# Kernel optimization log

Hardware: AMD Instinct MI355X
Metric: run time of the kernel (lower is better)

Reference implementation:

```python
import jax, jax.numpy as jnp
from jax import lax

D_MODEL = 1024
BATCH = 2
SEQ = 8192
DEPTH = 4

HEAD_DIM = 128
N_Q_HEADS = 8
N_KV_HEADS = 2
Q_PER_KV = N_Q_HEADS // N_KV_HEADS
ATTN_WIDTH = N_Q_HEADS * HEAD_DIM
KV_WIDTH = N_KV_HEADS * HEAD_DIM
WINDOW = 128
BLOCK = 128
ROPE_THETA = 10000.0

D_RNN = D_MODEL
N_RNN_BLOCKS = 8
RNN_BLOCK_W = D_RNN // N_RNN_BLOCKS
CONV_W = 4
LRU_C = 8.0

N_IN = ATTN_WIDTH + 2 * KV_WIDTH + 2 * D_RNN + 2 * D_MODEL
SPLITS = [ATTN_WIDTH,
          ATTN_WIDTH + KV_WIDTH,
          ATTN_WIDTH + 2 * KV_WIDTH,
          ATTN_WIDTH + 2 * KV_WIDTH + D_RNN,
          ATTN_WIDTH + 2 * KV_WIDTH + 2 * D_RNN,
          ATTN_WIDTH + 2 * KV_WIDTH + 2 * D_RNN + D_MODEL]

N_GROUPS = 4
EXPERTS_PER_GROUP = 8
N_EXPERTS = N_GROUPS * EXPERTS_PER_GROUP
TOP_K = 2
D_EXPERT = 512
MOE_BLOCK = 128

ALPHA = (2 * DEPTH) ** 0.25
BETA = (8 * DEPTH) ** -0.25
LN_EPS = 1e-5


def layer_norm(x, g, b):
    xf = x.astype(jnp.float32)
    mu = xf.mean(-1, keepdims=True)
    var = jnp.square(xf - mu).mean(-1, keepdims=True)
    y = (xf - mu) * lax.rsqrt(var + LN_EPS) * g.astype(jnp.float32) + b.astype(jnp.float32)
    return y.astype(x.dtype)


def rope(t):
    S = t.shape[1]
    inv = ROPE_THETA ** (-jnp.arange(0, HEAD_DIM, 2, dtype=jnp.float32) / HEAD_DIM)
    ang = jnp.arange(S, dtype=jnp.float32)[:, None] * inv[None, :]
    cos = jnp.cos(ang)[None, :, None, :]
    sin = jnp.sin(ang)[None, :, None, :]
    tf = t.astype(jnp.float32)
    t1, t2 = tf[..., : HEAD_DIM // 2], tf[..., HEAD_DIM // 2:]
    return jnp.concatenate([t1 * cos - t2 * sin, t2 * cos + t1 * sin], axis=-1).astype(t.dtype)


def window_attention(q, k, v, sink):
    B, S = q.shape[0], q.shape[1]
    nb = S // BLOCK
    qb = q.reshape(B, nb, BLOCK, N_KV_HEADS, Q_PER_KV, HEAD_DIM)

    def neighbours(t):
        tp = jnp.pad(t, ((0, 0), (BLOCK, BLOCK), (0, 0), (0, 0)))
        tp = tp.reshape(B, nb + 2, BLOCK, N_KV_HEADS, HEAD_DIM)
        return jnp.concatenate([tp[:, :-2], tp[:, 1:-1], tp[:, 2:]], axis=2)

    kw, vw = neighbours(k), neighbours(v)
    s = jnp.einsum('bnqhgd,bnkhd->bnhgqk', qb, kw,
                   preferred_element_type=jnp.float32) * (HEAD_DIM ** -0.5)
    qi = jnp.arange(BLOCK)[:, None]
    kj = jnp.arange(3 * BLOCK)[None, :]
    rel = kj - BLOCK - qi
    kpos = jnp.arange(nb)[:, None, None] * BLOCK + kj[None] - BLOCK
    mask = (jnp.abs(rel) <= WINDOW)[None] & (kpos >= 0) & (kpos < S)
    s = jnp.where(mask[None, :, None, None], s, -1e30)
    sk = sink.astype(jnp.float32).reshape(1, 1, N_KV_HEADS, Q_PER_KV, 1, 1)
    m = jnp.maximum(s.max(-1, keepdims=True), sk)
    p = jnp.exp(s - m)
    denom = p.sum(-1, keepdims=True) + jnp.exp(sk - m)
    p = (p / denom).astype(v.dtype)
    o = jnp.einsum('bnhgqk,bnkhd->bnqhgd', p, vw)
    return o.reshape(B, S, ATTN_WIDTH)


def centred_conv(x, w, b):
    S = x.shape[1]
    left = CONV_W // 2
    xp = jnp.pad(x, ((0, 0), (left, CONV_W - 1 - left), (0, 0)))
    y = xp[:, 0:S] * w[0]
    for tap in range(1, CONV_W):
        y = y + xp[:, tap:tap + S] * w[tap]
    return y + b


def block_diag(x, w, b):
    B, S = x.shape[0], x.shape[1]
    y = jnp.einsum('bsnc,ncd->bsnd', x.reshape(B, S, N_RNN_BLOCKS, RNN_BLOCK_W), w)
    return y.reshape(B, S, D_RNN) + b


def linear_scan(a, u):
    def comb(left, right):
        a1, b1 = left
        a2, b2 = right
        return a1 * a2, a2 * b1 + b2
    _, h = lax.associative_scan(comb, (a, u), axis=1)
    return h


def rg_lru(xc, w_r, b_r, w_i, b_i, lam, reverse):
    r = jax.nn.sigmoid(block_diag(xc, w_r, b_r).astype(jnp.float32))
    i = jax.nn.sigmoid(block_diag(xc, w_i, b_i).astype(jnp.float32))
    log_a = -LRU_C * r * jax.nn.softplus(-lam.astype(jnp.float32))
    a = jnp.exp(log_a)
    mult = jnp.sqrt(-jnp.expm1(2.0 * log_a))
    u = xc.astype(jnp.float32) * i * mult
    if reverse:
        h = jnp.flip(linear_scan(jnp.flip(a, 1), jnp.flip(u, 1)), 1)
    else:
        h = linear_scan(a, u)
    return h


def mixer(x, w_in, w_sink, w_conv, b_conv, w_rec_gate, b_rec_gate, w_in_gate, b_in_gate,
          lru_lambda, w_attn_o, w_rnn_o, w_out):
    B, S = x.shape[0], x.shape[1]
    z = x @ w_in
    q, k, v, xr, yr, ga, gr = jnp.split(z, SPLITS, axis=-1)
    q = rope(q.reshape(B, S, N_Q_HEADS, HEAD_DIM))
    k = rope(k.reshape(B, S, N_KV_HEADS, HEAD_DIM))
    v = v.reshape(B, S, N_KV_HEADS, HEAD_DIM)
    y_attn = window_attention(q, k, v, w_sink) @ w_attn_o

    xc = centred_conv(xr, w_conv, b_conv)
    h = (rg_lru(xc, w_rec_gate[0], b_rec_gate[0], w_in_gate[0], b_in_gate[0], lru_lambda[0], False)
         + rg_lru(xc, w_rec_gate[1], b_rec_gate[1], w_in_gate[1], b_in_gate[1], lru_lambda[1], True))
    y_rnn = (h.astype(x.dtype) * jax.nn.gelu(yr, approximate=True)) @ w_rnn_o

    merged = jax.nn.sigmoid(ga) * y_attn + jax.nn.sigmoid(gr) * y_rnn
    return merged @ w_out


def hier_moe(x, w_rg, b_rg, w_re, b_re, w_g, w_u, w_d):
    B, S, D = x.shape
    T = B * S
    xt = x.reshape(T, D)
    g_prob = jax.nn.softmax((xt @ w_rg + b_rg).astype(jnp.float32), axis=-1)
    g_val, g_idx = lax.top_k(g_prob, 1)
    e_logits = (xt @ w_re + b_re).astype(jnp.float32).reshape(T, N_GROUPS, EXPERTS_PER_GROUP)
    e_in_group = jnp.take_along_axis(e_logits, g_idx[:, :, None], axis=1)[:, 0]
    top_l, top_i = lax.top_k(e_in_group, TOP_K)
    gate = jax.nn.softmax(top_l, axis=-1) * g_val

    eid = (g_idx * EXPERTS_PER_GROUP + top_i).reshape(-1)
    tok = jnp.repeat(jnp.arange(T, dtype=jnp.int32), TOP_K)
    wt = gate.reshape(-1).astype(x.dtype)
    n_assign = T * TOP_K
    order = jnp.argsort(eid)
    se = eid[order]
    counts = jnp.bincount(eid, length=N_EXPERTS)
    starts = jnp.cumsum(counts) - counts
    pcounts = (counts + MOE_BLOCK - 1) // MOE_BLOCK * MOE_BLOCK
    pends = jnp.cumsum(pcounts)
    pstarts = pends - pcounts
    dest = pstarts[se] + jnp.arange(n_assign, dtype=jnp.int32) - starts[se]
    n_blocks = -(-n_assign // MOE_BLOCK) + N_EXPERTS
    n_rows = n_blocks * MOE_BLOCK
    buf_tok = jnp.full((n_rows,), T, jnp.int32).at[dest].set(tok[order])
    buf_w = jnp.zeros((n_rows,), x.dtype).at[dest].set(wt[order])
    block_e = jnp.minimum(jnp.searchsorted(pends, jnp.arange(n_blocks) * MOE_BLOCK, side='right'),
                          N_EXPERTS - 1)
    x_pad = jnp.concatenate([xt, jnp.zeros((1, D), xt.dtype)], axis=0)
    xb = x_pad[buf_tok].reshape(n_blocks, MOE_BLOCK, D)

    def expert_block(args):
        xblk, e = args
        hid = jax.nn.silu(xblk @ w_g[e]) * (xblk @ w_u[e])
        return hid @ w_d[e]

    yb = lax.map(expert_block, (xb, block_e)).reshape(n_rows, D) * buf_w[:, None]
    out = jnp.zeros((T + 1, D), x.dtype).at[buf_tok].add(yb)[:T]
    return out.reshape(B, S, D)


def setup_inputs(seed: int = 0) -> dict:
    key = jax.random.key(seed)
    ks = jax.random.split(key, 24)
    f32 = jnp.float32

    def nrm(k, shape, scale):
        return jax.random.normal(k, shape, f32) * scale

    x = nrm(ks[0], (BATCH, SEQ, D_MODEL), 1.0)
    col_scale = jnp.concatenate([jnp.ones((ATTN_WIDTH + KV_WIDTH,), f32),
                                 jnp.full((KV_WIDTH,), BETA, f32),
                                 jnp.ones((2 * D_RNN + 2 * D_MODEL,), f32)])
    w_in = nrm(ks[1], (DEPTH, D_MODEL, N_IN), D_MODEL ** -0.5) * col_scale
    w_sink = nrm(ks[2], (DEPTH, N_Q_HEADS), 0.5)
    w_conv = nrm(ks[3], (DEPTH, CONV_W, D_RNN), CONV_W ** -0.5)
    b_conv = nrm(ks[4], (DEPTH, D_RNN), 0.02)
    w_rec_gate = nrm(ks[5], (DEPTH, 2, N_RNN_BLOCKS, RNN_BLOCK_W, RNN_BLOCK_W), RNN_BLOCK_W ** -0.5)
    b_rec_gate = nrm(ks[6], (DEPTH, 2, D_RNN), 0.02)
    w_in_gate = nrm(ks[7], (DEPTH, 2, N_RNN_BLOCKS, RNN_BLOCK_W, RNN_BLOCK_W), RNN_BLOCK_W ** -0.5)
    b_in_gate = nrm(ks[8], (DEPTH, 2, D_RNN), 0.02)
    u = jax.random.uniform(ks[9], (DEPTH, 2, D_RNN), f32, 0.9, 0.999)
    s = u ** (1.0 / LRU_C)
    lru_lambda = jnp.log(s) - jnp.log1p(-s)
    w_attn_o = nrm(ks[10], (DEPTH, ATTN_WIDTH, D_MODEL), ATTN_WIDTH ** -0.5 * BETA)
    w_rnn_o = nrm(ks[11], (DEPTH, D_RNN, D_MODEL), D_RNN ** -0.5 * BETA)
    w_out = nrm(ks[12], (DEPTH, D_MODEL, D_MODEL), D_MODEL ** -0.5 * BETA)
    ln_g = 1.0 + nrm(ks[13], (DEPTH, 2, D_MODEL), 0.02)
    ln_b = nrm(ks[14], (DEPTH, 2, D_MODEL), 0.02)
    w_router_group = nrm(ks[15], (DEPTH, D_MODEL, N_GROUPS), D_MODEL ** -0.5)
    b_router_group = nrm(ks[16], (DEPTH, N_GROUPS), 0.01)
    w_router_expert = nrm(ks[17], (DEPTH, D_MODEL, N_EXPERTS), D_MODEL ** -0.5)
    b_router_expert = nrm(ks[18], (DEPTH, N_EXPERTS), 0.01)
    w_exp_gate = nrm(ks[19], (DEPTH, N_EXPERTS, D_MODEL, D_EXPERT), D_MODEL ** -0.5)
    w_exp_up = nrm(ks[20], (DEPTH, N_EXPERTS, D_MODEL, D_EXPERT), D_MODEL ** -0.5 * BETA)
    w_exp_down = nrm(ks[21], (DEPTH, N_EXPERTS, D_EXPERT, D_MODEL), D_EXPERT ** -0.5 * BETA)
    return {"x": x, "w_in": w_in, "w_sink": w_sink, "w_conv": w_conv, "b_conv": b_conv,
            "w_rec_gate": w_rec_gate, "b_rec_gate": b_rec_gate,
            "w_in_gate": w_in_gate, "b_in_gate": b_in_gate, "lru_lambda": lru_lambda,
            "w_attn_o": w_attn_o, "w_rnn_o": w_rnn_o, "w_out": w_out,
            "ln_g": ln_g, "ln_b": ln_b,
            "w_router_group": w_router_group, "b_router_group": b_router_group,
            "w_router_expert": w_router_expert, "b_router_expert": b_router_expert,
            "w_exp_gate": w_exp_gate, "w_exp_up": w_exp_up, "w_exp_down": w_exp_down}


def reference(x, w_in, w_sink, w_conv, b_conv, w_rec_gate, b_rec_gate, w_in_gate, b_in_gate,
              lru_lambda, w_attn_o, w_rnn_o, w_out, ln_g, ln_b,
              w_router_group, b_router_group, w_router_expert, b_router_expert,
              w_exp_gate, w_exp_up, w_exp_down):
    for l in range(DEPTH):
        mix = mixer(x, w_in[l], w_sink[l], w_conv[l], b_conv[l], w_rec_gate[l], b_rec_gate[l],
                    w_in_gate[l], b_in_gate[l], lru_lambda[l], w_attn_o[l], w_rnn_o[l], w_out[l])
        x = layer_norm(ALPHA * x + mix, ln_g[l, 0], ln_b[l, 0])
        ffn = hier_moe(x, w_router_group[l], b_router_group[l], w_router_expert[l], b_router_expert[l],
                       w_exp_gate[l], w_exp_up[l], w_exp_down[l])
        x = layer_norm(ALPHA * x + ffn, ln_g[l, 1], ln_b[l, 1])
    return x
```

## Files before the change

kernel.hip:

```cpp
#include <hip/hip_runtime.h>
#include <hip/hip_bf16.h>
#include <cstdio>
#include <cstdint>

#ifndef MK_ONE_LAUNCH
#define MK_ONE_LAUNCH 1
#endif
#ifndef EN_ATTN
#define EN_ATTN 1
#endif
#ifndef EN_RNN
#define EN_RNN 1
#endif
#ifndef EN_MOE
#define EN_MOE 1
#endif

constexpr int DM = 1024, NBATCH = 2, SEQ = 8192, TOK = NBATCH * SEQ, DEPTH = 4;
constexpr int HD = 128, NQH = 8, NKVH = 2, KVW = NKVH * HD, WIN = 128;
constexpr int NIN = 5632;
constexpr int NEXP = 32, DEXP = 512, MOE_ROWS_MAX = 40960, MOE_TILES_MAX = 160;
constexpr float ALPHA = 1.6817928305074292f;
constexpr float LN_EPS = 1e-5f;
constexpr int CHUNK = 128, NCHUNK = SEQ / CHUNK;
// ... 647 lines not shown
    const int c = lane & 7;
#pragma unroll
    for (int j = 0; j < 4; ++j) { const int n = (lane >> 3) + 8 * j; const LAS float* s = scr + (8 * c) * 33 + n;
        v4u o; o.x = pk2(s[0 * 33], s[1 * 33]); o.y = pk2(s[2 * 33], s[3 * 33]); o.z = pk2(s[4 * 33], s[5 * 33]); o.w = pk2(s[6 * 33], s[7 * 33]);
        *(v4u*)(WT + (size_t)dest_row<MAP>(n0 + n, aux) * K + k0 + 8 * c) = o; }
    LDS_WAIT(); asm volatile("" ::: "memory");
}
struct Ptrs {
    const float* in[22]; float* out; unsigned char* ws;
};
__device__ __forceinline__ void p0_prologue(const Ptrs& P, LAS unsigned char* lds, int vcu, int G, int wave, int lane) {
    LAS float* scr = (LAS float*)(lds + wave * 16384);
    const int gw = vcu * NWAVES + wave, NGW = G * NWAVES;
    bf16raw* WIN = (bf16raw*)(P.ws + WS_WIN); bf16raw* WAO = (bf16raw*)(P.ws + WS_WAO); bf16raw* WRO = (bf16raw*)(P.ws + WS_WRO); bf16raw* WOUT = (bf16raw*)(P.ws + WS_WOUT);
    bf16raw* WG = (bf16raw*)(P.ws + WS_WG); bf16raw* WGU = (bf16raw*)(P.ws + WS_WGU); bf16raw* WD = (bf16raw*)(P.ws + WS_WD);
    constexpr int I_IN = 16 * (NIN / 32);
    constexpr int I_SQ = 16 * 32;
    constexpr int I_G = 2 * 4;
    constexpr int I_E = 16 * 16;
    constexpr int N_IN = DEPTH * I_IN, N_SQ = DEPTH * I_SQ, N_G = DEPTH * 16 * I_G, N_E = DEPTH * NEXP * I_E;
    constexpr int NITEMS = N_IN + 3 * N_SQ + 2 * N_G + 3 * N_E;
    for (int it = gw; it < NITEMS; it += NGW) {
        int r = it;
        if (r < N_IN) { const int l = r / I_IN; p0_transpose_item<1>(P.in[1] + (size_t)l * DM * NIN, DM, NIN, WIN + (size_t)l * NIN * DM, 0, scr, r % I_IN, lane); continue; } r -= N_IN;
        if (r < N_SQ) { const int l = r / I_SQ; p0_transpose_item<0>(P.in[10] + (size_t)l * DM * DM, DM, DM, WAO + (size_t)l * DM * DM, 0, scr, r % I_SQ, lane); continue; } r -= N_SQ;
        if (r < N_SQ) { const int l = r / I_SQ; p0_transpose_item<0>(P.in[11] + (size_t)l * DM * DM, DM, DM, WRO + (size_t)l * DM * DM, 0, scr, r % I_SQ, lane); continue; } r -= N_SQ;
        if (r < N_SQ) { const int l = r / I_SQ; p0_transpose_item<0>(P.in[12] + (size_t)l * DM * DM, DM, DM, WOUT + (size_t)l * DM * DM, 0, scr, r % I_SQ, lane); continue; } r -= N_SQ;
        if (r < 2 * N_G) { const int gate = r / N_G; r -= gate * N_G; const int mat = r / I_G;
            const int l = mat >> 4, dir = (mat >> 3) & 1, n = mat & 7;
            p0_transpose_item<0>(P.in[gate ? 7 : 5] + (size_t)mat * 16384, 128, 128, WG + ((size_t)((l * 2 + dir) * 2 + gate) * 8 + n) * 16384, 0, scr, r % I_G, lane, -1.4426950408889634f); continue; }     r -= 2 * N_G;
        if (r < 2 * N_E) { const int s = r / N_E; r -= s * N_E; const int le = r / I_E;
            p0_transpose_item<2>(P.in[s ? 20 : 19] + (size_t)le * DM * DEXP, DM, DEXP, WGU + (size_t)le * 1024 * DM, s, scr, r % I_E, lane); continue; } r -= 2 * N_E;
        { const int le = r / I_E; p0_transpose_item<0>(P.in[21] + (size_t)le * DEXP * DM, DEXP, DM, WD + (size_t)le * DM * DEXP, 0, scr, r % I_E, lane); }
    }
    const int gt = gw * 64 + lane, NGT = NGW * 64;
    float* rc = (float*)(P.ws + WS_RCOS); float* rs = (float*)(P.ws + WS_RSIN);
    for (int i = gt; i < SEQ * 64; i += NGT) { const int t = i >> 6, f = i & 63;
        const float inv = (float)pow(10000.0, -(double)f / 64.0); const float ang = (float)t * inv;
        rc[i] = (float)cos((double)ang); rs[i] = (float)sin((double)ang); }
    float* sp = (float*)(P.ws + WS_SP);
    for (int i = gt; i < DEPTH * 2 * 1024; i += NGT) { const double lam = (double)P.in[9][i]; sp[i] = (float)(8.0 * log1p(exp(-lam))); }
    float* wr = (float*)(P.ws + WS_WR);
    for (int i = gt; i < DEPTH * 36 * 1024; i += NGT) { const int l = i / (36 * 1024), o = (i / 1024) % 36, k = i & 1023;
        wr[i] = o < 4 ? P.in[15][((size_t)l * 1024 + k) * 4 + o] : P.in[17][((size_t)l * 1024 + k) * 32 + (o - 4)]; }
    bf16raw* XB = (bf16raw*)(P.ws + WS_XB);
    for (int i = gt; i < TOK * DM / 8; i += NGT) { const f32x4 a = *(const f32x4*)(P.in[0] + (size_t)i * 8), b = *(const f32x4*)(P.in[0] + (size_t)i * 8 + 4);
        v4u o; o.x = pk2(a[0], a[1]); o.y = pk2(a[2], a[3]); o.z = pk2(b[0], b[1]); o.w = pk2(b[2], b[3]); *(v4u*)(XB + (size_t)i * 8) = o; }
}

constexpr int XC_LD = 272;
constexpr int SCAN_XC = 0, SCAN_OUT = 128 * XC_LD, OUT_LD = 528;
typedef float f32x4s __attribute__((ext_vector_type(4)));
__device__ __forceinline__ int xc_off(int row, int chunk) { return row * XC_LD + (((chunk + 4 * (row >> 4)) & 15) << 4); }
template <bool PASS2>
__device__ __forceinline__ void scan_unit(const Ptrs& P, LAS unsigned char* lds, int l, int b, int ch, int n, int tid, int wave, int lane) {
    const bf16raw* XR = (const bf16raw*)(P.ws + WS_XR);
    const int t0 = ch * CHUNK;
    const int col = lane & 15, q = lane >> 4, dcol = 16 * wave + col, gc = n * 128 + dcol;
    const f32x2* SUMM = (const f32x2*)(P.ws + WS_SUMM);
    f32x2 sm[2][16];
    if (PASS2) {
#pragma unroll
        for (int dir = 0; dir < 2; ++dir) {
            const int nlist = dir == 0 ? ch : (NCHUNK - 1 - ch), lo = (q * nlist) >> 2, hi = ((q + 1) * nlist) >> 2;
#pragma unroll
            for (int i = 0; i < 16; ++i) { const int idx = lo + i; const int ic = idx < NCHUNK ? idx : NCHUNK - 1; const int c2 = dir == 0 ? ic : (NCHUNK - 1 - ic);
                const f32x2 s = SUMM[((size_t)((b * 2 + dir) * NCHUNK + c2)) * 1024 + gc];
                sm[dir][i] = idx < hi ? s : (f32x2){1.f, 0.f}; }
        }
    }
    {
        const int cg = tid & 15, tl = tid >> 4, c0 = n * 128 + cg * 8;
        float xv[7][8];
#pragma unroll
        for (int i = 0; i < 7; ++i) { const int t = t0 + 4 * tl - 2 + i; const int tc = t < 0 ? 0 : (t >= SEQ ? SEQ - 1 : t);
            v4u raw = *(const v4u*)(XR + ((size_t)(b * SEQ + tc)) * 1024 + c0);
            if (t != tc) raw = (v4u){0u, 0u, 0u, 0u};
            xv[i][0] = bflo(raw.x); xv[i][1] = bfhi(raw.x); xv[i][2] = bflo(raw.y); xv[i][3] = bfhi(raw.y); xv[i][4] = bflo(raw.z); xv[i][5] = bfhi(raw.z); xv[i][6] = bflo(raw.w); xv[i][7] = bfhi(raw.w); }
        const float* wc = P.in[3] + (size_t)l * 4 * 1024 + c0; const float* bc = P.in[4] + (size_t)l * 1024 + c0;
        float w[4][8], bb[8];
#pragma unroll
        for (int tap = 0; tap < 4; ++tap) { const f32x4 a = *(const f32x4*)(wc + tap * 1024), c = *(const f32x4*)(wc + tap * 1024 + 4);
            w[tap][0] = a[0]; w[tap][1] = a[1]; w[tap][2] = a[2]; w[tap][3] = a[3]; w[tap][4] = c[0]; w[tap][5] = c[1]; w[tap][6] = c[2]; w[tap][7] = c[3]; }
        { const f32x4 a = *(const f32x4*)bc, c = *(const f32x4*)(bc + 4); bb[0] = a[0]; bb[1] = a[1]; bb[2] = a[2]; bb[3] = a[3]; bb[4] = c[0]; bb[5] = c[1]; bb[6] = c[2]; bb[7] = c[3]; }
#pragma unroll
        for (int j = 0; j < 4; ++j) { float o[8];
#pragma unroll
            for (int e = 0; e < 8; ++e) o[e] = bb[e] + w[0][e] * xv[j][e] + w[1][e] * xv[j + 1][e] + w[2][e] * xv[j + 2][e] + w[3][e] * xv[j + 3][e];
            v4u pk; pk.x = pk2(o[0], o[1]); pk.y = pk2(o[2], o[3]); pk.z = pk2(o[4], o[5]); pk.w = pk2(o[6], o[7]);
            *(LAS v4u*)(lds + SCAN_XC + xc_off(4 * tl + j, cg)) = pk; }
    }
    __syncthreads();
    const bf16raw* WG = (const bf16raw*)(P.ws + WS_WG);
    bf16x8 Bf[2][2][4];
    float br[2], bi[2], nsp2[2];
#pragma unroll
    for (int dir = 0; dir < 2; ++dir) {
#pragma unroll
        for (int gate = 0; gate < 2; ++gate)
#pragma unroll
            for (int ks = 0; ks < 4; ++ks) Bf[dir][gate][ks] = *(const bf16x8*)(WG + (((size_t)((l * 2 + dir) * 2 + gate) * 8 + n) * 128 + dcol) * 128 + 32 * ks + 8 * q);
        br[dir] = -1.4426950408889634f * P.in[6][(size_t)(l * 2 + dir) * 1024 + gc]; bi[dir] = -1.4426950408889634f * P.in[8][(size_t)(l * 2 + dir) * 1024 + gc];
        nsp2[dir] = -1.4426950408889634f * ((const float*)(P.ws + WS_SP))[(size_t)(l * 2 + dir) * 1024 + gc];
    }
    bf16x8 Bsel;
    { const int jt = 16 * (wave & 1) + col - 8 * q; v4u w;
      w.x = (jt == 0 ? 0x3F80u : 0u) | (jt == 1 ? 0x3F800000u : 0u); w.y = (jt == 2 ? 0x3F80u : 0u) | (jt == 3 ? 0x3F800000u : 0u);
      w.z = (jt == 4 ? 0x3F80u : 0u) | (jt == 5 ? 0x3F800000u : 0u); w.w = (jt == 6 ? 0x3F80u : 0u) | (jt == 7 ? 0x3F800000u : 0u);
      Bsel = __builtin_bit_cast(bf16x8, w); }
    const int wsel = wave >> 1;
#pragma unroll
    for (int dir = 0; dir < 2; ++dir) {
        float carry = 0.f, atot = 1.f;
        if (PASS2) {
            float A = 1.f, H = 0.f;
#pragma unroll
            for (int i = 0; i < 16; ++i) { H = sm[dir][i].x * H + sm[dir][i].y; A = A * sm[dir][i].x; }
#pragma unroll
            for (int k = 0; k < 4; ++k) { const float Ak = __shfl(A, col + 16 * k), Hk = __shfl(H, col + 16 * k); carry = Ak * carry + Hk; }
        }
#pragma unroll 1
        for (int hh = 0; hh < 2; ++hh) {
            const int tb = 64 * (dir == 0 ? hh : 1 - hh);
            float e1[16], e2[16], xq[16];
#pragma unroll
            for (int i = 0; i < 4; ++i) {
                const int row = tb + 16 * (col >> 2) + 4 * i + (col & 3);
                f32x4s accr = {br[dir], br[dir], br[dir], br[dir]}, acci = {bi[dir], bi[dir], bi[dir], bi[dir]}, accx = {0.f, 0.f, 0.f, 0.f};
#pragma unroll
                for (int ks = 0; ks < 4; ++ks) { const bf16x8 a = *(const LAS bf16x8*)(lds + SCAN_XC + xc_off(row, 4 * ks + q));
                    accr = __builtin_amdgcn_mfma_f32_16x16x32_bf16(a, Bf[dir][0][ks], accr, 0, 0, 0);
                    acci = __builtin_amdgcn_mfma_f32_16x16x32_bf16(a, Bf[dir][1][ks], acci, 0, 0, 0); }
                { const bf16x8 a = *(const LAS bf16x8*)(lds + SCAN_XC + xc_off(row, 4 * wsel + q)); accx = __builtin_amdgcn_mfma_f32_16x16x32_bf16(a, Bsel, accx, 0, 0, 0); }
#pragma unroll
                for (int j = 0; j < 4; ++j) { e1[4 * i + j] = accr[j]; e2[4 * i + j] = acci[j]; xq[4 * i + j] = accx[j]; }
            }
            float av[16], uv[16];
#pragma unroll
            for (int t = 0; t < 16; ++t) { e1[t] = __builtin_amdgcn_exp2f(e1[t]); e2[t] = __builtin_amdgcn_exp2f(e2[t]); }
#pragma unroll
            for (int t = 0; t < 16; ++t) { e1[t] = __builtin_amdgcn_rcpf(1.f + e1[t]); e2[t] = __builtin_amdgcn_rcpf(1.f + e2[t]); }
#pragma unroll
            for (int t = 0; t < 16; ++t) av[t] = __builtin_amdgcn_exp2f(nsp2[dir] * e1[t]);
#pragma unroll
            for (int t = 0; t < 16; ++t) uv[t] = xq[t] * e2[t] * __builtin_amdgcn_sqrtf(__builtin_fmaf(-av[t], av[t], 1.f));
            float Pc[16], Sc[16];
            if (dir == 0) { Pc[0] = av[0]; Sc[0] = uv[0];
#pragma unroll
                for (int t = 1; t < 16; ++t) { Pc[t] = Pc[t - 1] * av[t]; Sc[t] = av[t] * Sc[t - 1] + uv[t]; } }
            else { Pc[15] = av[15]; Sc[15] = uv[15];
#pragma unroll
                for (int t = 14; t >= 0; --t) { Pc[t] = Pc[t + 1] * av[t]; Sc[t] = av[t] * Sc[t + 1] + uv[t]; } }
            const float Pa = dir == 0 ? Pc[15] : Pc[0], Sa = dir == 0 ? Sc[15] : Sc[0];
            float hs = carry, run = carry;
#pragma unroll
            for (int k = 0; k < 4; ++k) { const int qq = dir == 0 ? k : 3 - k;
                const float Ak = __shfl(Pa, col + 16 * qq), Hk = __shfl(Sa, col + 16 * qq);
                if (qq == q) hs = run;
                run = Ak * run + Hk; atot *= Ak; }
            carry = run;
            if (PASS2) {
#pragma unroll
                for (int t = 0; t < 16; ++t) { const float h = Sc[t] + Pc[t] * hs;
                    LAS float* op = (LAS float*)(lds + SCAN_OUT + (tb + 16 * q + t) * OUT_LD + dcol * 4);
                    if (dir == 0) *op = h; else *op = *op + h; }
            }
        }
        if (!PASS2) { if (q == 0) ((f32x2*)(P.ws + WS_SUMM))[((size_t)((b * 2 + dir) * NCHUNK + ch)) * 1024 + gc] = (f32x2){atot, carry}; }
    }
    if (PASS2) {
        __syncthreads();
        const bf16raw* YG = (const bf16raw*)(P.ws + WS_YG); bf16raw* HG = (bf16raw*)(P.ws + WS_HG);
        const int cg = tid & 15, tl = tid >> 4, c0 = n * 128 + cg * 8;
#pragma unroll
        for (int j = 0; j < 4; ++j) { const int t = t0 + 4 * tl + j; const size_t go = ((size_t)(b * SEQ + t)) * 1024 + c0;
            const f32x4 h0 = *(const LAS f32x4*)(lds + SCAN_OUT + (4 * tl + j) * OUT_LD + cg * 32), h1 = *(const LAS f32x4*)(lds + SCAN_OUT + (4 * tl + j) * OUT_LD + cg * 32 + 16); const v4u yv = *(const v4u*)(YG + go);
            v4u o; o.x = pk2(h0[0] * bflo(yv.x), h0[1] * bfhi(yv.x)); o.y = pk2(h0[2] * bflo(yv.y), h0[3] * bfhi(yv.y));
            o.z = pk2(h1[0] * bflo(yv.z), h1[1] * bfhi(yv.z)); o.w = pk2(h1[2] * bflo(yv.w), h1[3] * bfhi(yv.w));
            *(v4u*)(HG + go) = o; }
    }
    __syncthreads();
}

__device__ __forceinline__ void ln1_router_phase(const Ptrs& P, LAS unsigned char* lds, int l, int vcu, int G, int tid, int wave, int lane) {
    const float* X1 = (const float*)(P.ws + WS_X1); float* X1O = P.out;
    bf16raw* XB = (bf16raw*)(P.ws + WS_XB);
    const float* gam = P.in[13] + (size_t)(l * 2 + 0) * 1024; const float* bet = P.in[14] + (size_t)(l * 2 + 0) * 1024;
    const float* WR = (const float*)(P.ws + WS_WR) + (size_t)l * 36 * 1024;
    LAS int* lcnt = (LAS int*)lds;
    if (tid < NEXP) lcnt[tid] = 0;
    __syncthreads();
    int* tok_e = (int*)(P.ws + WS_ROUTE + RT_TOKE); int* tok_pos = (int*)(P.ws + WS_ROUTE + RT_TOKPOS); float* tok_w = (float*)(P.ws + WS_ROUTE + RT_TOKW);
    f32x4 gv[4], bv[4];
#pragma unroll
    for (int j = 0; j < 4; ++j) { gv[j] = *(const f32x4*)(gam + 4 * lane + 256 * j); bv[j] = *(const f32x4*)(bet + 4 * lane + 256 * j); }
    const float mybias = lane < 4 ? P.in[16][l * 4 + lane] : (lane < 36 ? P.in[18][l * 32 + lane - 4] : 0.f);
    for (int it = 0; it < 2; ++it) { const int m0 = vcu * 64 + wave * 8 + it * 4;
        f32x4 x[4][4]; float lg[4];
#pragma unroll
        for (int r = 0; r < 4; ++r) {
            const float* row = X1 + (size_t)(m0 + r) * 1024; float* orow = X1O + (size_t)(m0 + r) * 1024; float s = 0.f;
#pragma unroll
            for (int j = 0; j < 4; ++j) { x[r][j] = *(const f32x4*)(row + 4 * lane + 256 * j); s += (x[r][j][0] + x[r][j][1]) + (x[r][j][2] + x[r][j][3]); }
            const float mean = wave_sum(s) * (1.f / 1024.f); float s2 = 0.f;
#pragma unroll
            for (int j = 0; j < 4; ++j) { x[r][j] = x[r][j] - mean; s2 += (x[r][j][0] * x[r][j][0] + x[r][j][1] * x[r][j][1]) + (x[r][j][2] * x[r][j][2] + x[r][j][3] * x[r][j][3]); }
            const float rstd = 1.f / sqrtf(wave_sum(s2) * (1.f / 1024.f) + LN_EPS);
#pragma unroll
            for (int j = 0; j < 4; ++j) { x[r][j] = x[r][j] * rstd * gv[j] + bv[j];
                *(f32x4*)(orow + 4 * lane + 256 * j) = x[r][j];
                v2u o; o.x = pk2(x[r][j][0], x[r][j][1]); o.y = pk2(x[r][j][2], x[r][j][3]);
                *(v2u*)(XB + (size_t)(m0 + r) * 1024 + 4 * lane + 256 * j) = o; }
            lg[r] = 0.f;
        }
#pragma unroll 4
        for (int o = 0; o < 36; ++o) {
            f32x4 w[4];
#pragma unroll
            for (int j = 0; j < 4; ++j) w[j] = *(const f32x4*)(WR + (size_t)o * 1024 + 4 * lane + 256 * j);
#pragma unroll
            for (int r = 0; r < 4; ++r) { float p = 0.f;
#pragma unroll
                for (int j = 0; j < 4; ++j) p += (x[r][j][0] * w[j][0] + x[r][j][1] * w[j][1]) + (x[r][j][2] * w[j][2] + x[r][j][3] * w[j][3]);
                p = wave_sum(p); if (lane == o) lg[r] = p; }
        }
#pragma unroll
        for (int r = 0; r < 4; ++r) {
            const float v = lg[r] + mybias;
            float g[4];
#pragma unroll
            for (int k = 0; k < 4; ++k) g[k] = __shfl(v, k);
            int gi = 0; float gm = g[0];
#pragma unroll
            for (int k = 1; k < 4; ++k) if (g[k] > gm) { gm = g[k]; gi = k; }
// ... 119 lines not shown
    LAS unsigned char* lds = (LAS unsigned char*)lds_raw;
    const int tid0 = threadIdx.x;
    const int G = gridDim.x, bx = blockIdx.x, vcu = (G % 8 == 0) ? (bx % 8) * (G / 8) + bx / 8 : bx;
    const int lo = args.ph_lo, hi = args.ph_hi, sub = args.sub;
    for (int u = tid0; u < (LDS_BYTES - 131072) / 4; u += NTHREADS) ((LAS unsigned*)(lds + 131072))[u] = 0u;
    __syncthreads();
    XcdBarrier bar; bar.bar = (unsigned*)(args.ws + WS_CTL) + CW_BAR; bar.x = 0; bar.st = nullptr;
    if (hi - lo > 1) bar = xcd_barrier_post((unsigned*)(args.ws + WS_CTL) + CW_BAR, (volatile LAS unsigned*)(lds + 131072 + 320) + 8);
    constexpr bool EN_MIX = (EN_ATTN || EN_RNN);

    if (lo == 0) {
        Ptrs P0;
#pragma unroll
        for (int i = 0; i < 22; ++i) P0.in[i] = args.in[i];
        P0.out = args.out; P0.ws = args.ws;
        if (PH_ON(10)) p0_prologue(P0, lds, vcu, G, __builtin_amdgcn_readfirstlane(tid0 >> 6), tid0 & 63);
        if (hi > 1) xcd_barrier(bar);
    }
    for (int ph = (lo == 0 ? 1 : lo); ph < hi; ++ph) {
        int tid_ = threadIdx.x; asm volatile("" : "+v"(tid_));
        const int tid = tid_, lane = tid & 63, wave = __builtin_amdgcn_readfirstlane(tid >> 6);
        const __attribute__((address_space(4))) unsigned char* kap = (const __attribute__((address_space(4))) unsigned char*)__builtin_amdgcn_kernarg_segment_ptr();
        asm volatile("" : "+s"(kap));
        const __attribute__((address_space(4))) Args* ap = (const __attribute__((address_space(4))) Args*)kap;
        Ptrs P;
#pragma unroll
        for (int i = 0; i < 22; ++i) P.in[i] = ap->in[i];
        P.out = ap->out; P.ws = ap->ws;
        unsigned char* ws = P.ws;
        bf16raw* XB = (bf16raw*)(ws + WS_XB); float* X1 = (float*)(ws + WS_X1); float* XRES = (float*)(ws + WS_XRES);
        bf16raw* Qb = (bf16raw*)(ws + WS_Q); bf16raw* Kb = (bf16raw*)(ws + WS_K); bf16raw* Vb = (bf16raw*)(ws + WS_V); bf16raw* XRb = (bf16raw*)(ws + WS_XR);
        bf16raw* YG = (bf16raw*)(ws + WS_YG); bf16raw* GA = (bf16raw*)(ws + WS_GA); bf16raw* GR = (bf16raw*)(ws + WS_GR);
        bf16raw* AO = (bf16raw*)(ws + WS_AO); bf16raw* HG = (bf16raw*)(ws + WS_HG); bf16raw* YA = (bf16raw*)(ws + WS_YA); bf16raw* MG = (bf16raw*)(ws + WS_MG);
        bf16raw* XS = (bf16raw*)(ws + WS_XS); bf16raw* HID = (bf16raw*)(ws + WS_HID); bf16raw* YB = (bf16raw*)(ws + WS_YB);
        {
            const int l = (ph - 1) / 10, s = (ph - 1) % 10;
            const float* xin = l == 0 ? P.in[0] : XRES;
            if (s == 0 && PH_ON(0)) {
                if (EN_MIX) {
                    pg8::Gemm g{XB, (const bf16raw*)(ws + WS_WIN) + (size_t)l * NIN * DM, TOK, NIN, DM}; pg8::StaticOrder S; S.init(TOK, NIN, G, bx);
                    pg8::EpiInProj E{Qb, Kb, Vb, XRb, YG, GA, GR, (const float*)(ws + WS_RCOS), (const float*)(ws + WS_RSIN)};
                    pg8::gemm_phase<pg8::EpiInProj, pg8::StaticOrder, true, true>(lds, g, S, E);
                }
            } else if (s == 1 && PH_ON(1)) {
                if (EN_ATTN && (sub & 1)) {
                    attn::Seam<attn::bf16> SM;
                    const attn::BlockRef<attn::bf16, attn::bf16> b0 = attn_block(P, l, 2 * vcu), b1 = attn_block(P, l, 2 * vcu + 1);
                    attn::causal_swa_prime<attn::bf16, attn::bf16>(b0, WIN, (char*)lds_raw, SM);
                    attn::causal_swa_block<attn::bf16, attn::bf16>(b0, b1, SEQ, WIN, (char*)lds_raw, SM);
                    attn::causal_swa_block<attn::bf16, attn::bf16>(b1, b1, SEQ, WIN, (char*)lds_raw, SM);
                    __syncthreads();
                }
                if (EN_RNN && (sub & 2)) {
                    for (int id = vcu; id < NBATCH * NCHUNK * 8; id += G) scan_unit<false>(P, lds, l, id >> 9, (id >> 3) & 63, id & 7, tid, wave, lane);
                }
            } else if (s == 2 && PH_ON(2)) {
                if (EN_ATTN && (sub & 1)) {
                    pg8::Gemm g{AO, (const bf16raw*)(ws + WS_WAO) + (size_t)l * DM * DM, TOK, DM, DM}; pg8::StaticOrder S; S.init(TOK, DM, G, bx);
                    pg8::EpiGate E{GA, nullptr, YA};
                    pg8::gemm_phase<pg8::EpiGate, pg8::StaticOrder, true, true>(lds, g, S, E);
                    __syncthreads();
                }
                if (EN_RNN && (sub & 2)) {
                    for (int id = vcu; id < NBATCH * NCHUNK * 8; id += G) scan_unit<true>(P, lds, l, id >> 9, (id >> 3) & 63, id & 7, tid, wave, lane);
                }
            } else if (s == 3 && PH_ON(3)) {
                if (EN_RNN) {
                    pg8::Gemm g{HG, (const bf16raw*)(ws + WS_WRO) + (size_t)l * DM * DM, TOK, DM, DM}; pg8::StaticOrder S; S.init(TOK, DM, G, bx);
                    pg8::EpiGate E{GR, EN_ATTN ? YA : nullptr, MG};
                    pg8::gemm_phase<pg8::EpiGate, pg8::StaticOrder, true, true>(lds, g, S, E);
                }
            } else if (s == 4 && PH_ON(4)) {
                if (EN_MIX) {
                    pg8::Gemm g{EN_RNN ? MG : YA, (const bf16raw*)(ws + WS_WOUT) + (size_t)l * DM * DM, TOK, DM, DM}; pg8::StaticOrder S; S.init(TOK, DM, G, bx);
                    pg8::EpiResid E{xin, X1, ALPHA};
                    pg8::gemm_phase<pg8::EpiResid, pg8::StaticOrder, true, true>(lds, g, S, E);
                } else resid_only_phase(P, xin, vcu, G, wave, lane);
            } else if (s == 5 && PH_ON(5)) {
                ln1_router_phase(P, lds, l, vcu, G, tid, wave, lane);
            } else if (s == 6 && PH_ON(6)) {
                if (EN_MOE) gather_phase(P, lds, l, vcu, G, tid, wave, lane);
            } else if (s == 7 && PH_ON(7)) {
                if (EN_MOE) {
                    const int* tile_e = (const int*)(ws + WS_ROUTE + RT_TILEE); const int nt = __builtin_amdgcn_readfirstlane(tile_e[MOE_TILES_MAX]);
                    pg8::Gemm g{XS, (const bf16raw*)(ws + WS_WGU) + (size_t)l * NEXP * 1024 * DM, nt * 256, 1024, DM}; pg8::MoeOrder S{tile_e, nt * 4, G, vcu};
                    pg8::EpiSwiGLU E{HID};
                    pg8::gemm_phase<pg8::EpiSwiGLU, pg8::MoeOrder, true, true>(lds, g, S, E);
                }
            } else if (s == 8 && PH_ON(8)) {
                if (EN_MOE) {
                    const int* tile_e = (const int*)(ws + WS_ROUTE + RT_TILEE); const int nt = __builtin_amdgcn_readfirstlane(tile_e[MOE_TILES_MAX]);
                    pg8::Gemm g{HID, (const bf16raw*)(ws + WS_WD) + (size_t)l * NEXP * DM * DEXP, nt * 256, 1024, DEXP}; pg8::MoeOrder S{tile_e, nt * 4, G, vcu};
                    pg8::EpiDown E{(const int*)(ws + WS_ROUTE + RT_SLOT), (const float*)(ws + WS_ROUTE + RT_ROWW), YB};
                    pg8::gemm_phase<pg8::EpiDown, pg8::MoeOrder, true, true>(lds, g, S, E);
                }
            } else if (PH_ON(9)) {
                ln2_phase(P, l, l == DEPTH - 1 ? P.out : XRES, EN_MOE != 0, vcu, G, wave, lane);
            }
        }
        if (ph + 1 < hi) xcd_barrier(bar);
    }
}

extern "C" void kernel_launch(void* const* d_in, const int* in_sizes, int n_in, void* d_out, int out_size, void* d_ws, size_t ws_size, hipStream_t stream) {
    static int grid = 0;
    if (grid == 0) {
        if (n_in != 22 || in_sizes[0] != TOK * DM || out_size != TOK * DM || ws_size < WS_END) { fprintf(stderr, "kernel_launch: unexpected shapes (n_in %d, in0 %d, out %d, ws %zu)\n", n_in, n_in > 0 ? in_sizes[0] : -1, out_size, ws_size); grid = -1; return; }
        int dev = 0, cus = 0, per_cu = 0;
        if (hipGetDevice(&dev) != hipSuccess || hipDeviceGetAttribute(&cus, hipDeviceAttributeMultiprocessorCount, dev) != hipSuccess) { grid = -1; return; }
        if (hipFuncSetAttribute((const void*)fwd_kernel, hipFuncAttributeMaxDynamicSharedMemorySize, LDS_BYTES) != hipSuccess) { fprintf(stderr, "kernel_launch: hipFuncSetAttribute failed\n"); grid = -1; return; }
        if (hipOccupancyMaxActiveBlocksPerMultiprocessor(&per_cu, (const void*)fwd_kernel, NTHREADS, LDS_BYTES) != hipSuccess || per_cu < 1) fprintf(stderr, "kernel_launch: occupancy query reports %d\n", per_cu);
        (void)hipGetLastError();
        grid = cus;
        if (grid != 256) { fprintf(stderr, "kernel_launch: built for 256 CUs, device has %d\n", cus); grid = -1; return; }
    }
    if (grid < 0) return;
    if (hipMemsetAsync((char*)d_ws + WS_CTL, 0, CTL_ZERO_BYTES, stream) != hipSuccess) { fprintf(stderr, "kernel_launch: hipMemsetAsync failed\n"); return; }
// ... 20 lines not shown
```

Measured before the change: 3.732 ms.

## Restructure RG-LRU scan into persistent phase with prefetch and precomputed carries

```diff
diff --git a/kernel.hip b/kernel.hip
--- a/kernel.hip
+++ b/kernel.hip
@@ -723,45 +723,37 @@
 constexpr int SCAN_XC = 0, SCAN_OUT = 128 * XC_LD, OUT_LD = 528;
 typedef float f32x4s __attribute__((ext_vector_type(4)));
 __device__ __forceinline__ int xc_off(int row, int chunk) { return row * XC_LD + (((chunk + 4 * (row >> 4)) & 15) << 4); }
+constexpr int SCAN_CW = SCAN_OUT + 128 * OUT_LD;
+constexpr int LDS_CARRY = 131072 + 1024;
+__device__ __forceinline__ void carry_prep(const Ptrs& P, LAS unsigned char* lds, int vcu, int G, int tid) {
+    const f32x2* SUMM = (const f32x2*)(P.ws + WS_SUMM);
+#pragma unroll 1
+    for (int k2 = 0; k2 < 2; ++k2) {
+        const int idx = tid + NTHREADS * k2, ui = idx >> 8, dir = (idx >> 7) & 1, chn = idx & 127;
+        const int id = vcu + G * ui, b = id >> 9, ch = (id >> 3) & 63, n = id & 7, gc = n * 128 + chn;
+        const int nlist = dir == 0 ? ch : (NCHUNK - 1 - ch);
+        const f32x2* base = SUMM + ((size_t)((b * 2 + dir) * NCHUNK)) * 1024 + gc;
+        float carry = 0.f;
+#pragma unroll 1
+        for (int i0 = 0; i0 < nlist; i0 += 16) {
+            f32x2 s[16];
+#pragma unroll
+            for (int i = 0; i < 16; ++i) { const int ii = i0 + i; const int ic = ii < NCHUNK ? ii : NCHUNK - 1; const int c2 = dir == 0 ? ic : (NCHUNK - 1 - ic); s[i] = base[(size_t)c2 * 1024]; }
+#pragma unroll
+            for (int i = 0; i < 16; ++i) { if (i0 + i < nlist) carry = s[i].x * carry + s[i].y; }
+        }
+        ((LAS float*)(lds + LDS_CARRY))[idx] = carry;
+    }
+}
 template <bool PASS2>
-__device__ __forceinline__ void scan_unit(const Ptrs& P, LAS unsigned char* lds, int l, int b, int ch, int n, int tid, int wave, int lane) {
+__device__ __forceinline__ void scan_phase(const Ptrs& P, LAS unsigned char* lds, int l, int vcu, int G, int tid, int wave, int lane) {
     const bf16raw* XR = (const bf16raw*)(P.ws + WS_XR);
-    const int t0 = ch * CHUNK;
+    const int n = vcu & 7;
     const int col = lane & 15, q = lane >> 4, dcol = 16 * wave + col, gc = n * 128 + dcol;
-    const f32x2* SUMM = (const f32x2*)(P.ws + WS_SUMM);
-    f32x2 sm[2][16];
-    if (PASS2) {
-#pragma unroll
-        for (int dir = 0; dir < 2; ++dir) {
-            const int nlist = dir == 0 ? ch : (NCHUNK - 1 - ch), lo = (q * nlist) >> 2, hi = ((q + 1) * nlist) >> 2;
-#pragma unroll
-            for (int i = 0; i < 16; ++i) { const int idx = lo + i; const int ic = idx < NCHUNK ? idx : NCHUNK - 1; const int c2 = dir == 0 ? ic : (NCHUNK - 1 - ic);
-                const f32x2 s = SUMM[((size_t)((b * 2 + dir) * NCHUNK + c2)) * 1024 + gc];
-                sm[dir][i] = idx < hi ? s : (f32x2){1.f, 0.f}; }
-        }
-    }
-    {
-        const int cg = tid & 15, tl = tid >> 4, c0 = n * 128 + cg * 8;
-        float xv[7][8];
-#pragma unroll
-        for (int i = 0; i < 7; ++i) { const int t = t0 + 4 * tl - 2 + i; const int tc = t < 0 ? 0 : (t >= SEQ ? SEQ - 1 : t);
-            v4u raw = *(const v4u*)(XR + ((size_t)(b * SEQ + tc)) * 1024 + c0);
-            if (t != tc) raw = (v4u){0u, 0u, 0u, 0u};
-            xv[i][0] = bflo(raw.x); xv[i][1] = bfhi(raw.x); xv[i][2] = bflo(raw.y); xv[i][3] = bfhi(raw.y); xv[i][4] = bflo(raw.z); xv[i][5] = bfhi(raw.z); xv[i][6] = bflo(raw.w); xv[i][7] = bfhi(raw.w); }
-        const float* wc = P.in[3] + (size_t)l * 4 * 1024 + c0; const float* bc = P.in[4] + (size_t)l * 1024 + c0;
-        float w[4][8], bb[8];
-#pragma unroll
-        for (int tap = 0; tap < 4; ++tap) { const f32x4 a = *(const f32x4*)(wc + tap * 1024), c = *(const f32x4*)(wc + tap * 1024 + 4);
-            w[tap][0] = a[0]; w[tap][1] = a[1]; w[tap][2] = a[2]; w[tap][3] = a[3]; w[tap][4] = c[0]; w[tap][5] = c[1]; w[tap][6] = c[2]; w[tap][7] = c[3]; }
-        { const f32x4 a = *(const f32x4*)bc, c = *(const f32x4*)(bc + 4); bb[0] = a[0]; bb[1] = a[1]; bb[2] = a[2]; bb[3] = a[3]; bb[4] = c[0]; bb[5] = c[1]; bb[6] = c[2]; bb[7] = c[3]; }
-#pragma unroll
-        for (int j = 0; j < 4; ++j) { float o[8];
-#pragma unroll
-            for (int e = 0; e < 8; ++e) o[e] = bb[e] + w[0][e] * xv[j][e] + w[1][e] * xv[j + 1][e] + w[2][e] * xv[j + 2][e] + w[3][e] * xv[j + 3][e];
-            v4u pk; pk.x = pk2(o[0], o[1]); pk.y = pk2(o[2], o[3]); pk.z = pk2(o[4], o[5]); pk.w = pk2(o[6], o[7]);
-            *(LAS v4u*)(lds + SCAN_XC + xc_off(4 * tl + j, cg)) = pk; }
-    }
-    __syncthreads();
+    const int cg = tid & 15, tl = tid >> 4, c0 = n * 128 + cg * 8;
+    if (tid < 160) { const int g2 = tid / 10, part = tid % 10;
+        const float* src = part < 8 ? P.in[3] + (size_t)l * 4 * 1024 + (part >> 1) * 1024 + n * 128 + g2 * 8 + (part & 1) * 4 : P.in[4] + (size_t)l * 1024 + n * 128 + g2 * 8 + (part & 1) * 4;
+        *(LAS f32x4*)(lds + SCAN_CW + (g2 * 40 + part * 4) * 4) = *(const f32x4*)src; }
     const bf16raw* WG = (const bf16raw*)(P.ws + WS_WG);
     bf16x8 Bf[2][2][4];
     float br[2], bi[2], nsp2[2];
@@ -780,77 +772,104 @@
       w.z = (jt == 4 ? 0x3F80u : 0u) | (jt == 5 ? 0x3F800000u : 0u); w.w = (jt == 6 ? 0x3F80u : 0u) | (jt == 7 ? 0x3F800000u : 0u);
       Bsel = __builtin_bit_cast(bf16x8, w); }
     const int wsel = wave >> 1;
-#pragma unroll
-    for (int dir = 0; dir < 2; ++dir) {
-        float carry = 0.f, atot = 1.f;
+    v4u xraw[7];
+#define SCAN_LOAD_ROWS(unit_id) do { const int b_ = (unit_id) >> 9, t0_ = (((unit_id) >> 3) & 63) * CHUNK; _Pragma("unroll") for (int i = 0; i < 7; ++i) { const int t = t0_ + 4 * tl - 2 + i; const int tc = t < 0 ? 0 : (t >= SEQ ? SEQ - 1 : t); \
+        v4u raw_ = *(const v4u*)(XR + ((size_t)(b_ * SEQ + tc)) * 1024 + c0); if (t != tc) raw_ = (v4u){0u, 0u, 0u, 0u}; xraw[i] = raw_; } } while (0)
+    SCAN_LOAD_ROWS(vcu);
+    __syncthreads();
+#pragma unroll 1
+    for (int k = 0; k < 4; ++k) {
+        const int id = vcu + G * k, b = id >> 9, ch = (id >> 3) & 63, t0 = ch * CHUNK;
+        v4u ygv[4];
+        {
+            float w[4][8], bb[8];
+            const LAS f32x4* cw = (const LAS f32x4*)(lds + SCAN_CW + cg * 160);
+#pragma unroll
+            for (int tap = 0; tap < 4; ++tap) { const f32x4 a = cw[2 * tap], c = cw[2 * tap + 1];
+                w[tap][0] = a[0]; w[tap][1] = a[1]; w[tap][2] = a[2]; w[tap][3] = a[3]; w[tap][4] = c[0]; w[tap][5] = c[1]; w[tap][6] = c[2]; w[tap][7] = c[3]; }
+            { const f32x4 a = cw[8], c = cw[9]; bb[0] = a[0]; bb[1] = a[1]; bb[2] = a[2]; bb[3] = a[3]; bb[4] = c[0]; bb[5] = c[1]; bb[6] = c[2]; bb[7] = c[3]; }
+            float xv[7][8];
+#pragma unroll
+            for (int i = 0; i < 7; ++i) { const v4u raw = xraw[i];
+                xv[i][0] = bflo(raw.x); xv[i][1] = bfhi(raw.x); xv[i][2] = bflo(raw.y); xv[i][3] = bfhi(raw.y); xv[i][4] = bflo(raw.z); xv[i][5] = bfhi(raw.z); xv[i][6] = bflo(raw.w); xv[i][7] = bfhi(raw.w); }
+#pragma unroll
+            for (int j = 0; j < 4; ++j) { float o[8];
+#pragma unroll
+                for (int e = 0; e < 8; ++e) o[e] = bb[e] + w[0][e] * xv[j][e] + w[1][e] * xv[j + 1][e] + w[2][e] * xv[j + 2][e] + w[3][e] * xv[j + 3][e];
+                v4u pk; pk.x = pk2(o[0], o[1]); pk.y = pk2(o[2], o[3]); pk.z = pk2(o[4], o[5]); pk.w = pk2(o[6], o[7]);
+                *(LAS v4u*)(lds + SCAN_XC + xc_off(4 * tl + j, cg)) = pk; }
+        }
+        __syncthreads();
+        if (k + 1 < 4) SCAN_LOAD_ROWS(vcu + G * (k + 1));
+#pragma unroll
+        for (int dir = 0; dir < 2; ++dir) {
+            float carry = 0.f, atot = 1.f;
+            if (PASS2 && dir == 1) { const bf16raw* YGp = (const bf16raw*)(P.ws + WS_YG);
+#pragma unroll
+                for (int j = 0; j < 4; ++j) ygv[j] = *(const v4u*)(YGp + ((size_t)(b * SEQ + t0 + 4 * tl + j)) * 1024 + c0); }
+            if (PASS2) carry = ((const LAS float*)(lds + LDS_CARRY))[(k * 2 + dir) * 128 + dcol];
+#pragma unroll 1
+            for (int hh = 0; hh < 2; ++hh) {
+                const int tb = 64 * (dir == 0 ? hh : 1 - hh);
+                float e1[16], e2[16], xq[16];
+#pragma unroll
+                for (int i = 0; i < 4; ++i) {
+                    const int row = tb + 16 * (col >> 2) + 4 * i + (col & 3);
+                    f32x4s accr = {br[dir], br[dir], br[dir], br[dir]}, acci = {bi[dir], bi[dir], bi[dir], bi[dir]}, accx = {0.f, 0.f, 0.f, 0.f};
+#pragma unroll
+                    for (int ks = 0; ks < 4; ++ks) { const bf16x8 a = *(const LAS bf16x8*)(lds + SCAN_XC + xc_off(row, 4 * ks + q));
+                        accr = __builtin_amdgcn_mfma_f32_16x16x32_bf16(a, Bf[dir][0][ks], accr, 0, 0, 0);
+                        acci = __builtin_amdgcn_mfma_f32_16x16x32_bf16(a, Bf[dir][1][ks], acci, 0, 0, 0); }
+                    { const bf16x8 a = *(const LAS bf16x8*)(lds + SCAN_XC + xc_off(row, 4 * wsel + q)); accx = __builtin_amdgcn_mfma_f32_16x16x32_bf16(a, Bsel, accx, 0, 0, 0); }
+#pragma unroll
+                    for (int j = 0; j < 4; ++j) { e1[4 * i + j] = accr[j]; e2[4 * i + j] = acci[j]; xq[4 * i + j] = accx[j]; }
+                }
+                float av[16], uv[16];
+#pragma unroll
+                for (int t = 0; t < 16; ++t) { e1[t] = __builtin_amdgcn_exp2f(e1[t]); e2[t] = __builtin_amdgcn_exp2f(e2[t]); }
+#pragma unroll
+                for (int t = 0; t < 16; ++t) { e1[t] = __builtin_amdgcn_rcpf(1.f + e1[t]); e2[t] = __builtin_amdgcn_rcpf(1.f + e2[t]); }
+#pragma unroll
+                for (int t = 0; t < 16; ++t) av[t] = __builtin_amdgcn_exp2f(nsp2[dir] * e1[t]);
+#pragma unroll
+                for (int t = 0; t < 16; ++t) uv[t] = xq[t] * e2[t] * __builtin_amdgcn_sqrtf(__builtin_fmaf(-av[t], av[t], 1.f));
+                float Pc[16], Sc[16];
+                if (dir == 0) { Pc[0] = av[0]; Sc[0] = uv[0];
+#pragma unroll
+                    for (int t = 1; t < 16; ++t) { Pc[t] = Pc[t - 1] * av[t]; Sc[t] = av[t] * Sc[t - 1] + uv[t]; } }
+                else { Pc[15] = av[15]; Sc[15] = uv[15];
+#pragma unroll
+                    for (int t = 14; t >= 0; --t) { Pc[t] = Pc[t + 1] * av[t]; Sc[t] = av[t] * Sc[t + 1] + uv[t]; } }
+                const float Pa = dir == 0 ? Pc[15] : Pc[0], Sa = dir == 0 ? Sc[15] : Sc[0];
+                float hs = carry, run = carry;
+#pragma unroll
+                for (int k = 0; k < 4; ++k) { const int qq = dir == 0 ? k : 3 - k;
+                    const float Ak = __shfl(Pa, col + 16 * qq), Hk = __shfl(Sa, col + 16 * qq);
+                    if (qq == q) hs = run;
+                    run = Ak * run + Hk; atot *= Ak; }
+                carry = run;
+                if (PASS2) {
+#pragma unroll
+                    for (int t = 0; t < 16; ++t) { const float h = Sc[t] + Pc[t] * hs;
+                        LAS float* op = (LAS float*)(lds + SCAN_OUT + (tb + 16 * q + t) * OUT_LD + dcol * 4);
+                        if (dir == 0) *op = h; else *op = *op + h; }
+                }
+            }
+            if (!PASS2) { if (q == 0) ((f32x2*)(P.ws + WS_SUMM))[((size_t)((b * 2 + dir) * NCHUNK + ch)) * 1024 + gc] = (f32x2){atot, carry}; }
+        }
         if (PASS2) {
-            float A = 1.f, H = 0.f;
-#pragma unroll
-            for (int i = 0; i < 16; ++i) { H = sm[dir][i].x * H + sm[dir][i].y; A = A * sm[dir][i].x; }
-#pragma unroll
-            for (int k = 0; k < 4; ++k) { const float Ak = __shfl(A, col + 16 * k), Hk = __shfl(H, col + 16 * k); carry = Ak * carry + Hk; }
+            __syncthreads();
+            bf16raw* HG = (bf16raw*)(P.ws + WS_HG);
+#pragma unroll
+            for (int j = 0; j < 4; ++j) { const int t = t0 + 4 * tl + j; const size_t go = ((size_t)(b * SEQ + t)) * 1024 + c0;
+                const f32x4 h0 = *(const LAS f32x4*)(lds + SCAN_OUT + (4 * tl + j) * OUT_LD + cg * 32), h1 = *(const LAS f32x4*)(lds + SCAN_OUT + (4 * tl + j) * OUT_LD + cg * 32 + 16); const v4u yv = ygv[j];
+                v4u o; o.x = pk2(h0[0] * bflo(yv.x), h0[1] * bfhi(yv.x)); o.y = pk2(h0[2] * bflo(yv.y), h0[3] * bfhi(yv.y));
+                o.z = pk2(h1[0] * bflo(yv.z), h1[1] * bfhi(yv.z)); o.w = pk2(h1[2] * bflo(yv.w), h1[3] * bfhi(yv.w));
+                *(v4u*)(HG + go) = o; }
         }
-#pragma unroll 1
-        for (int hh = 0; hh < 2; ++hh) {
-            const int tb = 64 * (dir == 0 ? hh : 1 - hh);
-            float e1[16], e2[16], xq[16];
-#pragma unroll
-            for (int i = 0; i < 4; ++i) {
-                const int row = tb + 16 * (col >> 2) + 4 * i + (col & 3);
-                f32x4s accr = {br[dir], br[dir], br[dir], br[dir]}, acci = {bi[dir], bi[dir], bi[dir], bi[dir]}, accx = {0.f, 0.f, 0.f, 0.f};
-#pragma unroll
-                for (int ks = 0; ks < 4; ++ks) { const bf16x8 a = *(const LAS bf16x8*)(lds + SCAN_XC + xc_off(row, 4 * ks + q));
-                    accr = __builtin_amdgcn_mfma_f32_16x16x32_bf16(a, Bf[dir][0][ks], accr, 0, 0, 0);
-                    acci = __builtin_amdgcn_mfma_f32_16x16x32_bf16(a, Bf[dir][1][ks], acci, 0, 0, 0); }
-                { const bf16x8 a = *(const LAS bf16x8*)(lds + SCAN_XC + xc_off(row, 4 * wsel + q)); accx = __builtin_amdgcn_mfma_f32_16x16x32_bf16(a, Bsel, accx, 0, 0, 0); }
-#pragma unroll
-                for (int j = 0; j < 4; ++j) { e1[4 * i + j] = accr[j]; e2[4 * i + j] = acci[j]; xq[4 * i + j] = accx[j]; }
-            }
-            float av[16], uv[16];
-#pragma unroll
-            for (int t = 0; t < 16; ++t) { e1[t] = __builtin_amdgcn_exp2f(e1[t]); e2[t] = __builtin_amdgcn_exp2f(e2[t]); }
-#pragma unroll
-            for (int t = 0; t < 16; ++t) { e1[t] = __builtin_amdgcn_rcpf(1.f + e1[t]); e2[t] = __builtin_amdgcn_rcpf(1.f + e2[t]); }
-#pragma unroll
-            for (int t = 0; t < 16; ++t) av[t] = __builtin_amdgcn_exp2f(nsp2[dir] * e1[t]);
-#pragma unroll
-            for (int t = 0; t < 16; ++t) uv[t] = xq[t] * e2[t] * __builtin_amdgcn_sqrtf(__builtin_fmaf(-av[t], av[t], 1.f));
-            float Pc[16], Sc[16];
-            if (dir == 0) { Pc[0] = av[0]; Sc[0] = uv[0];
-#pragma unroll
-                for (int t = 1; t < 16; ++t) { Pc[t] = Pc[t - 1] * av[t]; Sc[t] = av[t] * Sc[t - 1] + uv[t]; } }
-            else { Pc[15] = av[15]; Sc[15] = uv[15];
-#pragma unroll
-                for (int t = 14; t >= 0; --t) { Pc[t] = Pc[t + 1] * av[t]; Sc[t] = av[t] * Sc[t + 1] + uv[t]; } }
-            const float Pa = dir == 0 ? Pc[15] : Pc[0], Sa = dir == 0 ? Sc[15] : Sc[0];
-            float hs = carry, run = carry;
-#pragma unroll
-            for (int k = 0; k < 4; ++k) { const int qq = dir == 0 ? k : 3 - k;
-                const float Ak = __shfl(Pa, col + 16 * qq), Hk = __shfl(Sa, col + 16 * qq);
-                if (qq == q) hs = run;
-                run = Ak * run + Hk; atot *= Ak; }
-            carry = run;
-            if (PASS2) {
-#pragma unroll
-                for (int t = 0; t < 16; ++t) { const float h = Sc[t] + Pc[t] * hs;
-                    LAS float* op = (LAS float*)(lds + SCAN_OUT + (tb + 16 * q + t) * OUT_LD + dcol * 4);
-                    if (dir == 0) *op = h; else *op = *op + h; }
-            }
-        }
-        if (!PASS2) { if (q == 0) ((f32x2*)(P.ws + WS_SUMM))[((size_t)((b * 2 + dir) * NCHUNK + ch)) * 1024 + gc] = (f32x2){atot, carry}; }
-    }
-    if (PASS2) {
         __syncthreads();
-        const bf16raw* YG = (const bf16raw*)(P.ws + WS_YG); bf16raw* HG = (bf16raw*)(P.ws + WS_HG);
-        const int cg = tid & 15, tl = tid >> 4, c0 = n * 128 + cg * 8;
-#pragma unroll
-        for (int j = 0; j < 4; ++j) { const int t = t0 + 4 * tl + j; const size_t go = ((size_t)(b * SEQ + t)) * 1024 + c0;
-            const f32x4 h0 = *(const LAS f32x4*)(lds + SCAN_OUT + (4 * tl + j) * OUT_LD + cg * 32), h1 = *(const LAS f32x4*)(lds + SCAN_OUT + (4 * tl + j) * OUT_LD + cg * 32 + 16); const v4u yv = *(const v4u*)(YG + go);
-            v4u o; o.x = pk2(h0[0] * bflo(yv.x), h0[1] * bfhi(yv.x)); o.y = pk2(h0[2] * bflo(yv.y), h0[3] * bfhi(yv.y));
-            o.z = pk2(h1[0] * bflo(yv.z), h1[1] * bfhi(yv.z)); o.w = pk2(h1[2] * bflo(yv.w), h1[3] * bfhi(yv.w));
-            *(v4u*)(HG + go) = o; }
-    }
-    __syncthreads();
+    }
+#undef SCAN_LOAD_ROWS
 }
 
 __device__ __forceinline__ void ln1_router_phase(const Ptrs& P, LAS unsigned char* lds, int l, int vcu, int G, int tid, int wave, int lane) {
@@ -1076,9 +1095,10 @@
                     __syncthreads();
                 }
                 if (EN_RNN && (sub & 2)) {
-                    for (int id = vcu; id < NBATCH * NCHUNK * 8; id += G) scan_unit<false>(P, lds, l, id >> 9, (id >> 3) & 63, id & 7, tid, wave, lane);
+                    scan_phase<false>(P, lds, l, vcu, G, tid, wave, lane);
                 }
             } else if (s == 2 && PH_ON(2)) {
+                if (EN_RNN && (sub & 1)) carry_prep(P, lds, vcu, G, tid);
                 if (EN_ATTN && (sub & 1)) {
                     pg8::Gemm g{AO, (const bf16raw*)(ws + WS_WAO) + (size_t)l * DM * DM, TOK, DM, DM}; pg8::StaticOrder S; S.init(TOK, DM, G, bx);
                     pg8::EpiGate E{GA, nullptr, YA};
@@ -1086,7 +1106,7 @@
                     __syncthreads();
                 }
                 if (EN_RNN && (sub & 2)) {
-                    for (int id = vcu; id < NBATCH * NCHUNK * 8; id += G) scan_unit<true>(P, lds, l, id >> 9, (id >> 3) & 63, id & 7, tid, wave, lane);
+                    scan_phase<true>(P, lds, l, vcu, G, tid, wave, lane);
                 }
             } else if (s == 3 && PH_ON(3)) {
                 if (EN_RNN) {
```

After: 3.631 ms. 2.7% less time.
